# Kernel optimization log

Hardware: AMD Instinct MI355X
Metric: run time of the kernel (lower is better)

## Reference

```python
import math
import jax, jax.numpy as jnp
from jax import lax

D_MODEL = 1024
BATCH = 16
SEQ = 256
DEPTH = 2
DEC_BATCH = 8
DEC_SEQ = 1024
PAST_LEN = 512

GRID_W = 64
EPS = 1e-6
N_A_LAYERS = (DEPTH + 1) // 2
N_C_LAYERS = DEPTH // 2

MLA_HEADS = D_MODEL // 128
Q_RANK = D_MODEL // 4
KV_RANK = D_MODEL // 8
QK_NOPE = 64
QK_ROPE = 32
V_HEAD = 64
MLA_WIDTH = MLA_HEADS * V_HEAD
ATTN_SCALE = (QK_NOPE + QK_ROPE) ** -0.5
ROPE_THETA = 10000.0
Q_BLOCK = 128

CONV_WIDTH = D_MODEL // 2
CONV_K = 31

A_SPLITS = [Q_RANK, Q_RANK + KV_RANK, Q_RANK + KV_RANK + QK_ROPE,
            Q_RANK + KV_RANK + QK_ROPE + 2 * CONV_WIDTH]
A_MIX = MLA_WIDTH + CONV_WIDTH
A_IN = A_SPLITS[-1] + A_MIX

SSD_INNER = 2 * D_MODEL
SSD_HEAD_DIM = 64
SSD_HEADS = SSD_INNER // SSD_HEAD_DIM
SSD_GROUPS = 4
SSD_HPG = SSD_HEADS // SSD_GROUPS
SSD_STATE = 128
SSD_CONV_K = 5
SSD_CHUNK = 128
SSD_CONV_CH = SSD_INNER + 2 * SSD_GROUPS * SSD_STATE
C_IN = SSD_INNER + SSD_CONV_CH + 2 * SSD_HEADS


def rmsnorm(x, g):
    xf = x.astype(jnp.float32)
    y = xf * lax.rsqrt(jnp.mean(xf * xf, axis=-1, keepdims=True) + EPS)
    return (y * g.astype(jnp.float32)).astype(x.dtype)


def layernorm(x, g, b):
    xf = x.astype(jnp.float32)
    mu = jnp.mean(xf, axis=-1, keepdims=True)
    xc = xf - mu
    y = xc * lax.rsqrt(jnp.mean(xc * xc, axis=-1, keepdims=True) + EPS)
    return (y * g.astype(jnp.float32) + b.astype(jnp.float32)).astype(x.dtype)


def modulation(cond, w_mod, b_mod):
    m = jax.nn.silu(cond) @ w_mod + b_mod
    shift, scale, gate = jnp.split(m, 3, axis=-1)
    return shift[..., None, :], scale[..., None, :], gate[..., None, :]


def dwconv(x, w, b):
    k = w.shape[0]
    y = lax.conv_general_dilated(x, w[:, None, :].astype(x.dtype), window_strides=(1,),
                                 padding=[(k // 2, k // 2)],
                                 dimension_numbers=('NWC', 'WIO', 'NWC'),
                                 feature_group_count=x.shape[-1])
    return y + b


def axial_rope(length):
    rows = length // GRID_W
    row = jnp.repeat(jnp.arange(rows, dtype=jnp.float32), GRID_W)
    col = jnp.tile(jnp.arange(GRID_W, dtype=jnp.float32), rows)
    n_freq = QK_ROPE // 4
    inv = jnp.power(ROPE_THETA, -jnp.arange(n_freq, dtype=jnp.float32) / n_freq)
    ang = jnp.concatenate([row[:, None] * inv, col[:, None] * inv], axis=-1)
    return jnp.cos(ang), jnp.sin(ang)


def apply_rope(x, cos, sin):
    xf = x.astype(jnp.float32)
    x1, x2 = xf[..., 0::2], xf[..., 1::2]
    out = jnp.stack([x1 * cos - x2 * sin, x1 * sin + x2 * cos], axis=-1).reshape(x.shape)
    return out.astype(x.dtype)


def mla_attend(q_nope, q_rope, k_nope, k_rope, v):
    b, lq, h, _ = q_nope.shape
    nblk = lq // Q_BLOCK

    def to_blocks(t):
        return t.reshape(b, nblk, Q_BLOCK, *t.shape[2:]).swapaxes(0, 1)

    def one_block(qs):
        qn, qr = qs
        s = (jnp.einsum('bqhd,bkhd->bhqk', qn, k_nope, preferred_element_type=jnp.float32)
             + jnp.einsum('bqhr,bkr->bhqk', qr, k_rope, preferred_element_type=jnp.float32)) * ATTN_SCALE
        p = jax.nn.softmax(s, axis=-1).astype(v.dtype)
        return jnp.einsum('bhqk,bkhd->bqhd', p, v)

    out = lax.map(one_block, (to_blocks(q_nope), to_blocks(q_rope)))
    return out.swapaxes(0, 1).reshape(b, lq, h * V_HEAD)


def layer_a(h, w_in, g_q, g_kv, w_uq, w_uk, w_uv, conv_w, conv_b, ln_g, ln_b, w_out,
            ctx_ckv=None, ctx_krope=None):
    b, L, _ = h.shape
    u = h @ w_in
    q_lat, kv_lat, k_rope, glu, gate = jnp.split(u, A_SPLITS, axis=-1)
    ckv = rmsnorm(kv_lat, g_kv)
    q = (rmsnorm(q_lat, g_q) @ w_uq).reshape(b, L, MLA_HEADS, QK_NOPE + QK_ROPE)
    q_nope, q_rope = q[..., :QK_NOPE], q[..., QK_NOPE:]
    if ctx_ckv is None:
        ckv_all, krope_all = ckv, k_rope
    else:
        cos, sin = axial_rope(L)
        q_rope = apply_rope(q_rope, cos[:, None, :], sin[:, None, :])
        krope_all = jnp.concatenate([ctx_krope, apply_rope(k_rope, cos, sin)], axis=1)
        ckv_all = jnp.concatenate([ctx_ckv, ckv], axis=1)
    lk = ckv_all.shape[1]
    k_nope = (ckv_all @ w_uk).reshape(b, lk, MLA_HEADS, QK_NOPE)
    v = (ckv_all @ w_uv).reshape(b, lk, MLA_HEADS, V_HEAD)
    attn = mla_attend(q_nope, q_rope, k_nope, krope_all, v)
    ga, gb = jnp.split(glu, 2, axis=-1)
    cv = ga * jax.nn.sigmoid(gb)
    cv = jax.nn.silu(layernorm(dwconv(cv, conv_w, conv_b), ln_g, ln_b))
    mix = jnp.concatenate([attn, cv], axis=-1) * jax.nn.silu(gate)
    return mix @ w_out, ckv, k_rope


def ssd_scan(x, dt, a_neg, bm, cm, init):
    b, L, G, E, P = x.shape
    N = bm.shape[-1]
    nc, Q = L // SSD_CHUNK, SSD_CHUNK
    f32 = jnp.float32
    xf = x.astype(f32).reshape(b, nc, Q, G, E, P)
    bf = bm.astype(f32).reshape(b, nc, Q, G, N)
    cf = cm.astype(f32).reshape(b, nc, Q, G, N)
    dtc = dt.reshape(b, nc, Q, G, E)
    a_cum = jnp.cumsum(dtc * a_neg.reshape(G, E), axis=2)
    xdt = xf * dtc[..., None]
    seg = a_cum[:, :, :, None] - a_cum[:, :, None, :]
    causal = jnp.tril(jnp.ones((Q, Q), dtype=bool))[:, :, None, None]
    decay = jnp.exp(jnp.where(causal, seg, -jnp.inf))
    cb = jnp.einsum('bclgn,bcsgn->bclsg', cf, bf)
    y_diag = jnp.einsum('bclsg,bclsge,bcsgep->bclgep', cb, decay, xdt)
    decay_end = jnp.exp(a_cum[:, :, -1:] - a_cum)
    chunk_states = jnp.einsum('bcsgn,bcsge,bcsgep->bcgepn', bf, decay_end, xdt)
    chunk_decay = jnp.exp(a_cum[:, :, -1])

    def step(s, inp):
        st, dec = inp
        return s * dec[..., None, None] + st, s

    s0 = init.astype(f32).reshape(b, G, E, P, N)
    final, prev = lax.scan(step, s0, (chunk_states.swapaxes(0, 1), chunk_decay.swapaxes(0, 1)))
    prev = prev.swapaxes(0, 1)
    y_off = jnp.einsum('bclgn,bcgepn,bclge->bclgep', cf, prev, jnp.exp(a_cum))
    y = (y_diag + y_off).reshape(b, L, G, E, P)
    return y.astype(x.dtype), final.reshape(b, G * E, P, N)


def layer_c(h, w_in, conv_w, conv_b, dt_bias, a_log, d_skip, g_norm, w_out, init_state=None):
    b, L, _ = h.shape
    u = h @ w_in
    z, xbc, dt = jnp.split(u, [SSD_INNER, SSD_INNER + SSD_CONV_CH], axis=-1)
    xbc = jax.nn.silu(dwconv(xbc, conv_w, conv_b))
    xs, bm, cm = jnp.split(xbc, [SSD_INNER, SSD_INNER + SSD_GROUPS * SSD_STATE], axis=-1)
    xs = xs.reshape(b, L, SSD_GROUPS, SSD_HPG, SSD_HEAD_DIM)
    bm = bm.reshape(b, L, SSD_GROUPS, SSD_STATE)
    cm = cm.reshape(b, L, SSD_GROUPS, SSD_STATE)
    dt = jax.nn.softplus(dt.astype(jnp.float32).reshape(b, L, 2, SSD_HEADS) + dt_bias.astype(jnp.float32))
    a_neg = -jnp.exp(a_log.astype(jnp.float32))
    if init_state is None:
        init_state = jnp.zeros((b, 2, SSD_HEADS, SSD_HEAD_DIM, SSD_STATE), jnp.float32)
    y_f, s_f = ssd_scan(xs, dt[:, :, 0], a_neg[0], bm, cm, init_state[:, 0])
    y_b, s_b = ssd_scan(jnp.flip(xs, 1), jnp.flip(dt[:, :, 1], 1), a_neg[1],
                        jnp.flip(bm, 1), jnp.flip(cm, 1), init_state[:, 1])
    y = y_f + jnp.flip(y_b, 1) + d_skip.reshape(SSD_GROUPS, SSD_HPG, 1) * xs
    y = rmsnorm(y.reshape(b, L, SSD_INNER) * jax.nn.silu(z), g_norm)
    return y @ w_out, jnp.stack([s_f, s_b], axis=1)


def setup_inputs(seed: int = 0) -> dict:
    key = jax.random.key(seed)
    ks = iter(jax.random.split(key, 40))

    def nrm(shape, s):
        return s * jax.random.normal(next(ks), shape, jnp.float32)

    def gain(shape):
        return 1.0 + nrm(shape, 0.05)

    D = D_MODEL
    dt0 = jnp.exp(jax.random.uniform(next(ks), (N_C_LAYERS, 2, SSD_HEADS), jnp.float32,
                                     math.log(1e-3), math.log(1e-1)))
    dt_bias = dt0 + jnp.log(-jnp.expm1(-dt0))
    a_log = jnp.log(jax.random.uniform(next(ks), (N_C_LAYERS, 2, SSD_HEADS), jnp.float32, 1.0, 16.0))
    return {
        'x_prompt': nrm((BATCH, SEQ, D), 1.0),
        'x_sample': nrm((DEC_BATCH, DEC_SEQ, D), 1.0),
        'cache_ckv': nrm((DEC_BATCH, N_A_LAYERS, PAST_LEN, KV_RANK), 1.0),
        'cache_krope': nrm((DEC_BATCH, N_A_LAYERS, PAST_LEN, QK_ROPE), 1.0),
        'state_ssd': nrm((DEC_BATCH, N_C_LAYERS, 2, SSD_HEADS, SSD_HEAD_DIM, SSD_STATE), 0.5),
        'c': nrm((DEC_BATCH, D), 1.0),
        'c_ctx': nrm((D,), 1.0),
        'w_mod': nrm((DEPTH, D, 3 * D), 0.5 * D ** -0.5),
        'b_mod': nrm((DEPTH, 3 * D), 0.01),
        'g_pre': gain((DEPTH, D)),
        'g_final': gain((D,)),
        'a_w_in': nrm((N_A_LAYERS, D, A_IN), D ** -0.5),
        'a_g_q': gain((N_A_LAYERS, Q_RANK)),
        'a_g_kv': gain((N_A_LAYERS, KV_RANK)),
        'a_w_uq': nrm((N_A_LAYERS, Q_RANK, MLA_HEADS * (QK_NOPE + QK_ROPE)), Q_RANK ** -0.5),
        'a_w_uk': nrm((N_A_LAYERS, KV_RANK, MLA_HEADS * QK_NOPE), KV_RANK ** -0.5),
        'a_w_uv': nrm((N_A_LAYERS, KV_RANK, MLA_HEADS * V_HEAD), KV_RANK ** -0.5),
        'a_conv_w': nrm((N_A_LAYERS, CONV_K, CONV_WIDTH), CONV_K ** -0.5),
        'a_conv_b': nrm((N_A_LAYERS, CONV_WIDTH), 0.01),
        'a_ln_g': gain((N_A_LAYERS, CONV_WIDTH)),
        'a_ln_b': nrm((N_A_LAYERS, CONV_WIDTH), 0.01),
        'a_w_out': nrm((N_A_LAYERS, A_MIX, D), A_MIX ** -0.5),
        'c_w_in': nrm((N_C_LAYERS, D, C_IN), D ** -0.5),
        'c_conv_w': nrm((N_C_LAYERS, SSD_CONV_K, SSD_CONV_CH), SSD_CONV_K ** -0.5),
# ... rest of the reference not shown
```

## Files before the change

### kernel.hip

```cpp
#include <hip/hip_runtime.h>
#include <hip/hip_cooperative_groups.h>
#include <cstdio>
#include <cstdint>
#include <type_traits>
namespace cg = cooperative_groups;

#ifndef PF_C
#define PF_C 1
#endif
#ifndef PF_X
#define PF_X 0
#endif
#ifndef ONE_LAUNCH
#define ONE_LAUNCH 1
#endif

typedef unsigned short bf16_t;
typedef __attribute__((ext_vector_type(8))) short bf16x8;
typedef __attribute__((ext_vector_type(4))) short bf16x4;
typedef __attribute__((ext_vector_type(16))) float f32x16;
typedef __attribute__((ext_vector_type(4))) float f32x4;
typedef __attribute__((ext_vector_type(4))) unsigned u32x4;
typedef __attribute__((ext_vector_type(2))) unsigned u32x2;

// ... 478 lines not shown
};
struct EpiQ {
  DI void after_tile(int, unsigned char*) {}
  bf16_t* Q; const float* rope;
  DI void prep(int, int, unsigned char*) {}
  DI void wave_tile(const float* sT, int mr, int nc, int lane) {
    bf16_t* q = Q; const float* rp = rope;
    tile_rowwise8f(sT, lane, [=](int row, int col, f32x4 v, f32x4 w) {
      const int grow = mr + row, gcol = nc + col;
      const int c96 = gcol % 96;
      if (grow >= T_P && c96 >= 64) {
        const int pos = (grow - T_P) & 1023, ip = (c96 - 64) >> 1;
        const f32x4 cs = *(const f32x4*)(rp + (pos * 16 + ip) * 2);
        const f32x4 cs2 = *(const f32x4*)(rp + (pos * 16 + ip + 2) * 2);
        const float a0 = v.x * cs.x - v.y * cs.y, b0 = v.x * cs.y + v.y * cs.x;
        const float a1 = v.z * cs.z - v.w * cs.w, b1 = v.z * cs.w + v.w * cs.z;
        const float a2 = w.x * cs2.x - w.y * cs2.y, b2 = w.x * cs2.y + w.y * cs2.x;
        const float a3 = w.z * cs2.z - w.w * cs2.w, b3 = w.z * cs2.w + w.w * cs2.z;
        v.x = a0; v.y = b0; v.z = a1; v.w = b1; w.x = a2; w.y = b2; w.z = a3; w.w = b3;
      }
      u32x4 o; o.x = pk2(v.x, v.y); o.y = pk2(v.z, v.w); o.z = pk2(w.x, w.y); o.w = pk2(w.z, w.w);
      *(u32x4*)(q + (size_t)grow * 768 + gcol) = o;
    });
  }
};
struct EpiKV {
  DI void after_tile(int, unsigned char*) {}
  bf16_t* KN; bf16_t* VTP; bf16_t* VTS;
  DI void prep(int, int, unsigned char*) {}
  DI void wave_tile(const float* sT, int mr, int nc, int lane) {
    if (nc < 512) {
      bf16_t* kn = KN;
      tile_rowwise8(sT, lane, [=](int row, int col, u32x4 o) {
        *(u32x4*)(kn + (size_t)(mr + row) * 512 + nc + col) = o;
      });
    } else {
      const int hh = (nc - 512) >> 6;
      bf16_t* base; int Lk, key0;
      if (mr < T_P) { const int b = mr >> 8; key0 = mr & 255; Lk = 256; base = VTP + (size_t)(b * 8 + hh) * 64 * 256; }
      else { const int r2 = mr - T_P, b = r2 / 1536; key0 = r2 - b * 1536; Lk = 1536; base = VTS + (size_t)(b * 8 + hh) * 64 * 1536; }
#pragma unroll 2
      for (int it = 0; it < 8; ++it) {
        const int d = (lane >> 3) + 8 * it, k8 = (lane & 7) * 8;
        const float* sp = sT + k8 * 68 + d;
        u32x4 o;
        o.x = pk2(sp[0], sp[68]); o.y = pk2(sp[2 * 68], sp[3 * 68]); o.z = pk2(sp[4 * 68], sp[5 * 68]); o.w = pk2(sp[6 * 68], sp[7 * 68]);
        *(u32x4*)(base + (size_t)d * Lk + key0 + k8) = o;
      }
    }
  }
};
struct EpiRes {
  const float* modp; int layer; const float* xA; const float* xB; const bf16_t* xin; bf16_t* outb; float* sGate; int gate_n0;
  DI void prep(int m0, int n0, unsigned char* smem) {
    sGate = (float*)(smem + 2 * 36864);
    const int cond = cond_of_row(m0);
    __syncthreads();
    if (threadIdx.x < 128) sGate[threadIdx.x] = modp_sum(modp, layer, cond, 2048 + n0 + threadIdx.x);
    gate_n0 = n0;
  }
  template <int NIT = 16>
  DI void wave_tile(const float* sT, int mr, int nc, int lane) {
    const float* xa = xA; const float* xb = xB; const bf16_t* xi = xin; bf16_t* o = outb; const float* sg = sGate + (nc - gate_n0);
    tile_rowwise8f<NIT>(sT, lane, [=](int row, int col, f32x4 v, f32x4 w) {
      const int grow = mr + row, gcol = nc + col;
      const f32x4 g0 = *(const f32x4*)(sg + col), g1 = *(const f32x4*)(sg + col + 4);
      f32x4 x0, x1;
      if (xi != nullptr) {
        const u32x4 xw = *(const u32x4*)(xi + (size_t)grow * 1024 + gcol);
        x0.x = bflo(xw.x); x0.y = bfhi(xw.x); x0.z = bflo(xw.y); x0.w = bfhi(xw.y);
        x1.x = bflo(xw.z); x1.y = bfhi(xw.z); x1.z = bflo(xw.w); x1.w = bfhi(xw.w);
      } else {
        const float* xp = (grow < T_P) ? (xa + (size_t)grow * 1024 + gcol) : (xb + (size_t)(grow - T_P) * 1024 + gcol);
        x0 = *(const f32x4*)xp; x1 = *(const f32x4*)(xp + 4);
      }
      u32x4 r;
      r.x = pk2(x0.x + g0.x * v.x, x0.y + g0.y * v.y); r.y = pk2(x0.z + g0.z * v.z, x0.w + g0.w * v.w);
      r.z = pk2(x1.x + g1.x * w.x, x1.y + g1.y * w.y); r.w = pk2(x1.z + g1.z * w.z, x1.w + g1.w * w.w);
      *(u32x4*)(o + (size_t)grow * 1024 + gcol) = r;
    });
  }
};
struct EpiCin {
  bf16_t* Z; bf16_t* XBCR; float* DT; const float* dtb;
  DI void prep(int, int, unsigned char*) {}
  template <int NIT = 16>
  DI void wave_tile(const float* sT, int mr, int nc, int lane) {
    if (nc < 2048) {
      bf16_t* z = Z;
      tile_rowwise8<NIT>(sT, lane, [=](int row, int col, u32x4 o) {
        *(u32x4*)(z + (size_t)(mr + row) * 2048 + nc + col) = o;
      });
    } else if (nc < 5120) {
      bf16_t* x = XBCR;
      tile_rowwise8<NIT>(sT, lane, [=](int row, int col, u32x4 o) {
        *(u32x4*)(x + (size_t)(mr + row) * 3072 + (nc - 2048) + col) = o;
      });
    } else if (nc < 5184) {
      float* dt = DT; const float* b = dtb;
      tile_rowwise<NIT>(sT, lane, [=](int row, int col, f32x4 v) {
        const int c = nc - 5120 + col;
        const f32x4 bias = *(const f32x4*)(b + c);
        f32x4 r;
        { const float x = v.x + bias.x; r.x = fmaxf(x, 0.f) + log1pf(__expf(-fabsf(x))); }
        { const float x = v.y + bias.y; r.y = fmaxf(x, 0.f) + log1pf(__expf(-fabsf(x))); }
        { const float x = v.z + bias.z; r.z = fmaxf(x, 0.f) + log1pf(__expf(-fabsf(x))); }
        { const float x = v.w + bias.w; r.w = fmaxf(x, 0.f) + log1pf(__expf(-fabsf(x))); }
        *(f32x4*)(dt + (size_t)(mr + row) * 64 + c) = r;
      });
    }
  }
};

template <bool IL = false, int KH = 1, class Epi>
DI void gemm_phase(const bf16_t* A, int lda, const bf16_t* Bt, int ldb, int K, int mtiles, int ntiles, unsigned char* smem, Epi& epi) {
  if ((gridDim.x & 7) == 0 && (mtiles & 7) == 0) {
    const int xcd = blockIdx.x & 7, j = blockIdx.x >> 3, nb = gridDim.x >> 3, mper = mtiles >> 3;
    for (int idx = j; idx < mper * ntiles; idx += nb) {
      const int nt = idx / mper, mt = xcd * mper + (idx - nt * mper);
      epi.prep(mt * 128, nt * 128, smem);
      gemm_tile<Epi, 0, IL, KH>(A, lda, Bt, ldb, K, mt * 128, nt * 128, smem, epi);
    }
  } else {
    for (int t = blockIdx.x; t < mtiles * ntiles; t += gridDim.x) {
      const int mt = t / ntiles, nt = t - mt * ntiles;
      epi.prep(mt * 128, nt * 128, smem);
      gemm_tile<Epi, 0, IL, KH>(A, lda, Bt, ldb, K, mt * 128, nt * 128, smem, epi);
    }
  }
}

template <class Epi>
DI void gemm_tile_big(const bf16_t* __restrict__ A, int lda, const bf16_t* __restrict__ Bt, int ldb, int K,
                      int m0, int n0, unsigned char* smem, Epi& epi) {
  bf16_t* sA = (bf16_t*)smem;
  bf16_t* sB = sA + 256 * 32;
  constexpr int BUFE = 384 * 32;
  const int tid = threadIdx.x, lane = tid & 63, wave = tid >> 6, wm = wave >> 1, wn = wave & 1, l31 = lane & 31, hf = lane >> 5;
  const int lr = tid >> 2, lch = tid & 3;
  const bf16_t* ga = A + (size_t)(m0 + lr) * lda + lch * 8;
  const bf16_t* gb = Bt + (size_t)(n0 + lr) * ldb + lch * 8;
  const int wofs = lr * 32 + ((lch ^ ((lr >> 2) & 3)) << 3);
  const int rsw = (l31 >> 2) & 3;
  const int rofA = (wm * 128 + l31) * 32, rofB = (wn * 64 + l31) * 32;
  u32x4 ra0[4], rb0[2], ra1[4], rb1[2];
  f32x16 acc[4][2];
#pragma unroll
  for (int i = 0; i < 4; ++i)
#pragma unroll
    for (int j = 0; j < 2; ++j)
#pragma unroll
      for (int r = 0; r < 16; ++r) acc[i][j][r] = 0.f;
  const int nk = K >> 5;
#define GB_LOAD(RA, RB, KT) { _Pragma("unroll") for (int i = 0; i < 4; ++i) RA[i] = *(const u32x4*)(ga + (size_t)(64 * i) * lda + (KT) * 32); \
                              _Pragma("unroll") for (int i = 0; i < 2; ++i) RB[i] = *(const u32x4*)(gb + (size_t)(64 * i) * ldb + (KT) * 32); }
#define GB_STORE(RA, RB, SLOT) { bf16_t* nA = sA + (SLOT) * BUFE; bf16_t* nB = sB + (SLOT) * BUFE; \
                              _Pragma("unroll") for (int i = 0; i < 4; ++i) *(u32x4*)(nA + wofs + 64 * 32 * i) = RA[i]; \
                              _Pragma("unroll") for (int i = 0; i < 2; ++i) *(u32x4*)(nB + wofs + 64 * 32 * i) = RB[i]; }
#define GB_COMPUTE(SLOT) { const bf16_t* cA = sA + (SLOT) * BUFE; const bf16_t* cB = sB + (SLOT) * BUFE; _Pragma("unroll") for (int ks = 0; ks < 2; ++ks) { \
      const int co = (((ks * 2 + hf) ^ rsw) << 3); \
      bf16x8 af[4], bfr[2]; \
      _Pragma("unroll") for (int i = 0; i < 4; ++i) af[i] = *(const bf16x8*)(cA + rofA + 32 * 32 * i + co); \
      _Pragma("unroll") for (int j = 0; j < 2; ++j) bfr[j] = *(const bf16x8*)(cB + rofB + 32 * 32 * j + co); \
      __builtin_amdgcn_s_setprio(1); \
      _Pragma("unroll") for (int i = 0; i < 4; ++i) { acc[i][0] = MFMA32(bfr[0], af[i], acc[i][0]); acc[i][1] = MFMA32(bfr[1], af[i], acc[i][1]); } \
      __builtin_amdgcn_s_setprio(0); } }
  GB_LOAD(ra0, rb0, 0)
  __syncthreads();
  GB_STORE(ra0, rb0, 0)
  GB_LOAD(ra0, rb0, 1)
  if (nk > 2) GB_LOAD(ra1, rb1, 2)
  for (int kt = 0; kt < nk; kt += 2) {
    __syncthreads();
    GB_STORE(ra0, rb0, 1)
    if (kt + 3 < nk) GB_LOAD(ra0, rb0, kt + 3)
    GB_COMPUTE(0)
    __syncthreads();
    if (kt + 2 < nk) {
      GB_STORE(ra1, rb1, 0)
      if (kt + 4 < nk) GB_LOAD(ra1, rb1, kt + 4)
// ... 277 lines not shown
#pragma unroll
        for (int r = 0; r < 16; ++r) S[sub][r] = 0.f;
#pragma unroll
        for (int ks = 0; ks < 6; ++ks) {
          const bf16x8 a = *(const bf16x8*)(sK + (sub * 32 + l31) * 104 + ks * 16 + hf * 8);
          S[sub] = MFMA32(a, qf[ks], S[sub]);
        }
      }
      float mx = -INFINITY;
#pragma unroll
      for (int r = 0; r < 16; ++r) { mx = fmaxf(mx, S[0][r]); mx = fmaxf(mx, S[1][r]); }
      mx = fmaxf(mx, __shfl_xor(mx, 32));
      const float m_new = fmaxf(m_run, mx * SC);
      const float alpha = fexp2(m_run - m_new);
      m_run = m_new;
      float ps = 0.f;
#pragma unroll
      for (int sub = 0; sub < 2; ++sub)
#pragma unroll
        for (int r = 0; r < 16; ++r) { const float e = fexp2(S[sub][r] * SC - m_new); S[sub][r] = e; ps += e; }
      lsum = lsum * alpha + ps;
#pragma unroll
      for (int r = 0; r < 16; ++r) { O[0][r] *= alpha; O[1][r] *= alpha; }
#pragma unroll
      for (int sub = 0; sub < 2; ++sub)
#pragma unroll
        for (int s2 = 0; s2 < 2; ++s2) {
          u32x4 pw;
          pw.x = pk2(S[sub][8 * s2 + 0], S[sub][8 * s2 + 1]); pw.y = pk2(S[sub][8 * s2 + 2], S[sub][8 * s2 + 3]);
          pw.z = pk2(S[sub][8 * s2 + 4], S[sub][8 * s2 + 5]); pw.w = pk2(S[sub][8 * s2 + 6], S[sub][8 * s2 + 7]);
          const bf16x8 pf = __builtin_bit_cast(bf16x8, pw);
#pragma unroll
          for (int dt = 0; dt < 2; ++dt) {
            const bf16_t* vp = sV + (dt * 32 + l31) * 72 + sub * 32 + s2 * 16 + hf * 4;
            const u32x2 lo = *(const u32x2*)vp, hi = *(const u32x2*)(vp + 8);
            u32x4 aw; aw.x = lo.x; aw.y = lo.y; aw.z = hi.x; aw.w = hi.y;
            O[dt] = MFMA32(__builtin_bit_cast(bf16x8, aw), pf, O[dt]);
          }
        }
    };
    gload(0, rkA, rvA);
    __syncthreads();
    lstore(0, rkA, rvA);
    gload(1, rkA, rvA);
    gload(2, rkB, rvB);
    for (int kt = 0; kt < nkt; kt += 2) {
      __syncthreads();
      compute(0);
      lstore(1, rkA, rvA);
      if (kt + 3 < nkt) gload(kt + 3, rkA, rvA);
      __syncthreads();
      compute(1);
      if (kt + 2 < nkt) { lstore(0, rkB, rvB); if (kt + 4 < nkt) gload(kt + 4, rkB, rvB); }
    }
    lsum += __shfl_xor(lsum, 32);
    const float inv = 1.f / lsum;
    __syncthreads();
    {
      float* sT = (float*)smem + wave * (32 * 68);
#pragma unroll
      for (int dt = 0; dt < 2; ++dt)
#pragma unroll
        for (int q4 = 0; q4 < 4; ++q4) {
          f32x4 v = {O[dt][4 * q4] * inv, O[dt][4 * q4 + 1] * inv, O[dt][4 * q4 + 2] * inv, O[dt][4 * q4 + 3] * inv};
          *(f32x4*)(sT + l31 * 68 + dt * 32 + 8 * q4 + 4 * hf) = v;
        }
      const int trow0 = tok0 + wave * 32;
      tile_rowwise8f<8>(sT, lane, [=](int row, int col, f32x4 v, f32x4 w) {
        const size_t tk = (size_t)(trow0 + row);
        const u32x4 gw = *(const u32x4*)(UA + tk * 2464 + 1440 + h * 64 + col);
        u32x4 o;
        o.x = pk2(v.x * siluf(bflo(gw.x)), v.y * siluf(bfhi(gw.x)));
        o.y = pk2(v.z * siluf(bflo(gw.y)), v.w * siluf(bfhi(gw.y)));
        o.z = pk2(w.x * siluf(bflo(gw.z)), w.y * siluf(bfhi(gw.z)));
        o.w = pk2(w.z * siluf(bflo(gw.w)), w.w * siluf(bfhi(gw.w)));
        *(u32x4*)(MIX + tk * 1024 + h * 64 + col) = o;
      });
    }
  }
}

DI void phase_conv5(const Params& p) {
  const int tid = threadIdx.x;
  const bf16_t* XR = (const bf16_t*)(p.ws + WS_XBCR);
  bf16_t* XC = (bf16_t*)(p.ws + WS_XBC);
  const float* cw = p.in[23];
  const float* cb = p.in[24];
  const int c = tid * 12;
  float w[5][12], bias[12];
#pragma unroll
  for (int k = 0; k < 5; ++k)
#pragma unroll
    for (int q = 0; q < 3; ++q) {
      const f32x4 a = *(const f32x4*)(cw + k * 3072 + c + 4 * q);
      w[k][4 * q] = a.x; w[k][4 * q + 1] = a.y; w[k][4 * q + 2] = a.z; w[k][4 * q + 3] = a.w;
    }
#pragma unroll
  for (int q = 0; q < 3; ++q) {
    const f32x4 a = *(const f32x4*)(cb + c + 4 * q);
    bias[4 * q] = a.x; bias[4 * q + 1] = a.y; bias[4 * q + 2] = a.z; bias[4 * q + 3] = a.w;
  }
  for (int tile = blockIdx.x; tile < T_ALL / 8; tile += gridDim.x) {
    const int t0 = tile * 8;
    int s0, s1;
    if (t0 < T_P) { s0 = t0 & ~255; s1 = s0 + 256; } else { s0 = T_P + ((t0 - T_P) & ~1023); s1 = s0 + 1024; }
    unsigned raw[12][6];
#pragma unroll
    for (int r = 0; r < 12; ++r) {
      const int row = t0 - 2 + r;
      u32x2 u0 = {0u, 0u}; u32x4 u1 = {0u, 0u, 0u, 0u};
      if (row >= s0 && row < s1) {
        const u32x2* sp = (const u32x2*)(XR + (size_t)row * 3072 + c);
        u0 = sp[0]; const u32x2 m = sp[1], h2 = sp[2];
        u1.x = m.x; u1.y = m.y; u1.z = h2.x; u1.w = h2.y;
      }
      raw[r][0] = u0.x; raw[r][1] = u0.y; raw[r][2] = u1.x; raw[r][3] = u1.y; raw[r][4] = u1.z; raw[r][5] = u1.w;
    }
#pragma unroll
    for (int t = 0; t < 8; ++t) {
      float a[12];
#pragma unroll
      for (int e = 0; e < 12; ++e) a[e] = bias[e];
#pragma unroll
      for (int k = 0; k < 5; ++k)
#pragma unroll
        for (int d = 0; d < 6; ++d) {
          const unsigned u = raw[t + k][d];
          a[2 * d] += bflo(u) * w[k][2 * d]; a[2 * d + 1] += bfhi(u) * w[k][2 * d + 1];
        }
      u32x2 o[3];
#pragma unroll
      for (int q = 0; q < 3; ++q) { o[q].x = pk2(siluf(a[4 * q]), siluf(a[4 * q + 1])); o[q].y = pk2(siluf(a[4 * q + 2]), siluf(a[4 * q + 3])); }
      u32x2* dp = (u32x2*)(XC + (size_t)(t0 + t) * 3072 + c);
      dp[0] = o[0]; dp[1] = o[1]; dp[2] = o[2];
    }
  }
}

DI void phase_scan(const Params& p, unsigned char* smem) {
  const int tid = threadIdx.x, lane = tid & 63, wave = tid >> 6, l31 = lane & 31, hf = lane >> 5;
  bf16_t* sB = (bf16_t*)smem;
  bf16_t* sXT = sB + 128 * 136;
  bf16_t* sS = sXT + 64 * 136;
  float* sAc = (float*)(sS + 64 * 136);
  float* sDt = sAc + 128;
  float* sWg = sDt + 128;
  float* sTot = sWg + 128;
  bf16_t* sYst = (bf16_t*)(sTot + 4);
  const bf16_t* XC = (const bf16_t*)(p.ws + WS_XBC);
  const float* DT = (const float*)(p.ws + WS_DT);
  const float LOG2E = 1.4426950408889634f;
  const int lt = (blockIdx.x * 2 >= gridDim.x) ? 3 - wave : wave;
  int nb, j0, xcd;
  if ((gridDim.x & 7) == 0) { xcd = blockIdx.x & 7; j0 = blockIdx.x >> 3; nb = gridDim.x >> 3; }
  else { xcd = 0; j0 = blockIdx.x; nb = gridDim.x; }
  const int per = ((gridDim.x & 7) == 0) ? 192 : 1536;
  for (int idx = j0; idx < per; idx += nb) {
    int item;
    if ((gridDim.x & 7) == 0) item = (idx < 64) ? (xcd * 64 + idx) : (512 + xcd * 128 + (idx - 64));
    else item = idx;
    const bool smp = item < 512;
    const int it = smp ? item : item - 512;
    const int e8 = it & 7, g = (it >> 3) & 3, dir = (it >> 5) & 1, b = it >> 6, h = g * 8 + e8;
    const int L = smp ? 1024 : 256, nc = L >> 7;
    const int tokbase = smp ? (T_P + b * 1024) : (b * 256);
    const float a_neg = -fexp(p.in[26][dir * 32 + h]) * LOG2E;
    const float dsk = p.in[27][h];
    bf16_t* Y = (bf16_t*)(p.ws + (dir ? WS_YB : WS_YF));
    f32x16 accS[2];
    if (smp) {
      const float* st = p.in[4] + ((size_t)(b * 2 + dir) * 32 + h) * 8192;
#pragma unroll
      for (int pt = 0; pt < 2; ++pt)
#pragma unroll
        for (int q4 = 0; q4 < 4; ++q4) {
          const f32x4 v4 = *(const f32x4*)(st + (pt * 32 + l31) * 128 + wave * 32 + 8 * q4 + 4 * hf);
          accS[pt][4 * q4] = v4.x; accS[pt][4 * q4 + 1] = v4.y; accS[pt][4 * q4 + 2] = v4.z; accS[pt][4 * q4 + 3] = v4.w;
        }
    } else {
#pragma unroll
      for (int pt = 0; pt < 2; ++pt)
#pragma unroll
        for (int r = 0; r < 16; ++r) accS[pt][r] = 0.f;
    }
    u32x4 rB[8], rX[4]; float rdt = 0.f; bf16x8 cf[8];
    auto prefetch = [&](int c) {
#pragma unroll
      for (int i = 0; i < 8; ++i) {
        const int ch = tid + 256 * i; const int r = ch >> 4, part = ch & 15;
        const int pos = c * 128 + r; const int tok = tokbase + (dir ? (L - 1 - pos) : pos);
        rB[i] = *(const u32x4*)(XC + (size_t)tok * 3072 + 2048 + g * 128 + part * 8);
      }
#if PF_X
#pragma unroll
      for (int i = 0; i < 4; ++i) {
        const int ch = tid + 256 * i; const int r = ch & 127, part = ch >> 7;
        const int pos = c * 128 + r; const int tok = tokbase + (dir ? (L - 1 - pos) : pos);
        rX[i] = *(const u32x4*)(XC + (size_t)tok * 3072 + h * 64 + part * 8);
      }
#endif
      if (tid < 128) {
        const int pos = c * 128 + tid; const int tok = tokbase + (dir ? (L - 1 - pos) : pos);
        rdt = DT[(size_t)tok * 64 + dir * 32 + h];
      }
    };
    auto load_cf = [&](int c) {
      const int pos = c * 128 + lt * 32 + l31; const int tok = tokbase + (dir ? (L - 1 - pos) : pos);
      const bf16_t* cp = XC + (size_t)tok * 3072 + 2560 + g * 128 + hf * 8;
#pragma unroll
      for (int ks = 0; ks < 8; ++ks) cf[ks] = *(const bf16x8*)(cp + ks * 16);
    };
    prefetch(0);
#if PF_C
    load_cf(0);
#endif
    __syncthreads();
// ... 235 lines not shown
  const bf16_t* X2 = (const bf16_t*)(p.ws + WS_X2);
  const int nw = gridDim.x * 4;
  for (int row = blockIdx.x * 4 + wave; row < T_ALL; row += 2 * nw) {
    const int row2 = row + nw;
    const bool has2 = row2 < T_ALL;
    const int rb = has2 ? row2 : row;
    u32x4 a[2], b[2];
#pragma unroll
    for (int jj = 0; jj < 2; ++jj) { a[jj] = *(const u32x4*)(X2 + (size_t)row * 1024 + lane * 8 + 512 * jj); b[jj] = *(const u32x4*)(X2 + (size_t)rb * 1024 + lane * 8 + 512 * jj); }
    float va[16], vb[16]; float ss = 0.f, ss2 = 0.f;
#pragma unroll
    for (int jj = 0; jj < 2; ++jj) {
      const unsigned aw[4] = {a[jj].x, a[jj].y, a[jj].z, a[jj].w}, bw[4] = {b[jj].x, b[jj].y, b[jj].z, b[jj].w};
#pragma unroll
      for (int e = 0; e < 4; ++e) {
        va[jj * 8 + 2 * e] = bflo(aw[e]); va[jj * 8 + 2 * e + 1] = bfhi(aw[e]);
        vb[jj * 8 + 2 * e] = bflo(bw[e]); vb[jj * 8 + 2 * e + 1] = bfhi(bw[e]);
      }
    }
#pragma unroll
    for (int i = 0; i < 16; ++i) { ss += va[i] * va[i]; ss2 += vb[i] * vb[i]; }
    ss = wave_sum(ss); ss2 = wave_sum(ss2);
    const float rstd = rsqrtf(ss * (1.f / 1024.f) + 1e-6f), rstd2 = rsqrtf(ss2 * (1.f / 1024.f) + 1e-6f);
    float* yr = p.out + OUT_Y + (size_t)row * 1024;
    float* yr2 = p.out + OUT_Y + (size_t)rb * 1024;
#pragma unroll
    for (int jj = 0; jj < 2; ++jj)
#pragma unroll
      for (int hq = 0; hq < 2; ++hq) {
        const int c = lane * 8 + 512 * jj + 4 * hq;
        const f32x4 gg = *(const f32x4*)(g + c);
        const int i0 = jj * 8 + hq * 4;
        f32x4 o = {va[i0] * rstd * gg.x, va[i0 + 1] * rstd * gg.y, va[i0 + 2] * rstd * gg.z, va[i0 + 3] * rstd * gg.w};
        *(f32x4*)(yr + c) = o;
        if (has2) {
          f32x4 o2 = {vb[i0] * rstd2 * gg.x, vb[i0 + 1] * rstd2 * gg.y, vb[i0 + 2] * rstd2 * gg.z, vb[i0 + 3] * rstd2 * gg.w};
          *(f32x4*)(yr2 + c) = o2;
        }
      }
  }
}

constexpr int N_PHASES = 14;
#ifndef PHASE_ONLY
#define PHASE_ONLY -1
#endif
#define PH_EN(k) (PHASE_ONLY < 0 || PHASE_ONLY == (k))

#ifndef DUP_MASK
#define DUP_MASK 0
#endif
#define RUN_PHASE(k, ...) if (PH_EN(k) && ph_lo <= (k) && (k) < ph_hi) { if ((k) > ph_lo) xcd_barrier(xb); __VA_ARGS__ \
    if ((DUP_MASK >> (k)) & 1) { xcd_barrier(xb); __VA_ARGS__ } }

__global__ void __launch_bounds__(NTHR, 2) mega(Params p, int ph_lo, int ph_hi) {
  extern __shared__ __attribute__((aligned(16))) unsigned char smem[];
  volatile LAS unsigned* xst = (volatile LAS unsigned*)(smem + LDS_BYTES - 16);
  if (threadIdx.x == 0) { xst[0] = 0u; xst[1] = 0u; xst[2] = 0u; xst[3] = 0u; }
  __syncthreads();
  XcdBarrier xb = xcd_barrier_post((unsigned*)(p.ws + WS_BAR), xst);
  if (ph_hi > 1000) cg::this_grid().sync();
  RUN_PHASE(0, phase0(p, smem);)
  RUN_PHASE(1, phase_h(p, 0, p.in[0], p.in[1], nullptr, (bf16_t*)(p.ws + WS_H0), smem);)
  RUN_PHASE(2, {
    EpiAin e{(bf16_t*)(p.ws + WS_UA)};
    gemm_phase<true>((const bf16_t*)(p.ws + WS_H0), 1024, (const bf16_t*)(p.ws + WS_WT_AIN), 1024, 1024, 96, 20, smem, e);
  })
  RUN_PHASE(3, phase3(p, smem);)
  RUN_PHASE(4, {
    EpiQ eq{(bf16_t*)(p.ws + WS_Q), (const float*)(p.ws + WS_ROPE)};
    gemm_phase<true>((const bf16_t*)(p.ws + WS_QN), 256, (const bf16_t*)(p.ws + WS_WT_UQ), 256, 256, 96, 6, smem, eq);
    EpiKV ek{(bf16_t*)(p.ws + WS_KN), (bf16_t*)(p.ws + WS_VTP), (bf16_t*)(p.ws + WS_VTS)};
    gemm_phase<true>((const bf16_t*)(p.ws + WS_CKV), 128, (const bf16_t*)(p.ws + WS_WT_UKV), 128, 128, 128, 8, smem, ek);
  })
  RUN_PHASE(5, phase_attn(p, smem);)
  RUN_PHASE(6, {
    EpiRes e{(const float*)(p.ws + WS_MODP), 0, p.in[0], p.in[1], nullptr, (bf16_t*)(p.out + OUT_Y), nullptr, 0};
    gemm_phase<true>((const bf16_t*)(p.ws + WS_MIX), 1024, (const bf16_t*)(p.ws + WS_WT_AOUT), 1024, 1024, 96, 8, smem, e);
    if ((gridDim.x & 7) == 0 && gridDim.x == 512) { const int j = blockIdx.x >> 3; if (j >= 32) convert_c_weights(p, (j - 32) * 8 + (blockIdx.x & 7), 256, smem); }
    else convert_c_weights(p, blockIdx.x, gridDim.x, smem);
  })
  RUN_PHASE(7, phase_h(p, 1, nullptr, nullptr, (const bf16_t*)(p.out + OUT_Y), (bf16_t*)(p.ws + WS_H1), smem);)
  RUN_PHASE(8, {
    EpiCin e{(bf16_t*)(p.ws + WS_Z), (bf16_t*)(p.ws + WS_XBCR), (float*)(p.ws + WS_DT), p.in[25]};
    gemm_phase<true>((const bf16_t*)(p.ws + WS_H1), 1024, (const bf16_t*)(p.ws + WS_WT_CIN), 1024, 1024, 96, 41, smem, e);
  })
  RUN_PHASE(9, phase_conv5(p);)
  RUN_PHASE(10, phase_scan(p, smem);)
  RUN_PHASE(11, phase_combine(p);)
  RUN_PHASE(12, {
    EpiRes e{(const float*)(p.ws + WS_MODP), 1, nullptr, nullptr, (const bf16_t*)(p.out + OUT_Y), (bf16_t*)(p.ws + WS_X2), nullptr, 0};
    gemm_phase<true, 2>((const bf16_t*)(p.ws + WS_Z), 2048, (const bf16_t*)(p.ws + WS_WT_COUT), 2048, 1024, 96, 8, smem, e);
  })
  RUN_PHASE(13, phase_final(p);)
}

extern "C" void kernel_launch(void* const* d_in, const int* in_sizes, int n_in, void* d_out, int out_size,
                              void* d_ws, size_t ws_size, hipStream_t stream) {
  static int grid_blocks = 0;
  if (grid_blocks == 0) {
    if (n_in != 30 || ws_size < WS_NEED) {
      fprintf(stderr, "kernel_launch: expected 30 inputs and >= %zu B of workspace, got %d / %zu\n", (size_t)WS_NEED, n_in, ws_size);
      grid_blocks = -1; return;
    }
    int dev = 0, cus = 0, per_cu = 0;
    hipGetDevice(&dev);
    hipDeviceGetAttribute(&cus, hipDeviceAttributeMultiprocessorCount, dev);
    if (hipFuncSetAttribute((const void*)mega, hipFuncAttributeMaxDynamicSharedMemorySize, LDS_BYTES) != hipSuccess)
      fprintf(stderr, "kernel_launch: hipFuncSetAttribute failed\n");
    if (hipOccupancyMaxActiveBlocksPerMultiprocessor(&per_cu, (const void*)mega, NTHR, LDS_BYTES) != hipSuccess || per_cu < 1) {
      fprintf(stderr, "kernel_launch: occupancy query failed (%d)\n", per_cu);
      per_cu = 1;
    }
    if (per_cu > 2) per_cu = 2;
    grid_blocks = cus * per_cu;
    (void)hipGetLastError();
  }
  if (grid_blocks < 0) return;
  Params p{};
  for (int i = 0; i < 30; ++i) p.in[i] = (const float*)d_in[i];
  p.out = (float*)d_out;
  p.ws = (unsigned char*)d_ws;
#if ONE_LAUNCH
  if (hipMemsetAsync((unsigned char*)d_ws + WS_BAR, 0, XCD_BAR_WORDS * 4, stream) != hipSuccess) fprintf(stderr, "kernel_launch: memset of barrier words failed\n");
  int lo = 0, hi = N_PHASES;
  void* args[] = {&p, &lo, &hi};
  hipError_t e = hipLaunchCooperativeKernel((const void*)mega, dim3(grid_blocks), dim3(NTHR), args, LDS_BYTES, stream);
  if (e != hipSuccess) fprintf(stderr, "cooperative launch failed: %s (grid %d)\n", hipGetErrorString(e), grid_blocks);
#else
  for (int ph = 0; ph < N_PHASES; ++ph) {
    hipLaunchKernelGGL(mega, dim3(grid_blocks), dim3(NTHR), LDS_BYTES, stream, p, ph, ph + 1);
  }
#endif
}
```

Baseline: 823.3 us.

## Fuse depthwise conv into C-layer input GEMM epilogue with halo boundary pass

```diff
diff --git a/kernel.hip b/kernel.hip
--- a/kernel.hip
+++ b/kernel.hip
@@ -584,7 +584,7 @@
   }
 };
 struct EpiCin {
-  bf16_t* Z; bf16_t* XBCR; float* DT; const float* dtb;
+  bf16_t* Z; bf16_t* RAWB; bf16_t* XC; float* DT; const float* dtb; const float* cw; const float* cb;
   DI void prep(int, int, unsigned char*) {}
   template <int NIT = 16>
   DI void wave_tile(const float* sT, int mr, int nc, int lane) {
@@ -594,10 +594,48 @@
         *(u32x4*)(z + (size_t)(mr + row) * 2048 + nc + col) = o;
       });
     } else if (nc < 5120) {
-      bf16_t* x = XBCR;
-      tile_rowwise8<NIT>(sT, lane, [=](int row, int col, u32x4 o) {
-        *(u32x4*)(x + (size_t)(mr + row) * 3072 + (nc - 2048) + col) = o;
-      });
+      const int cbase = nc - 2048, col = (lane & 7) * 8, rg = lane >> 3;
+      float w[5][8], bias[8];
+#pragma unroll
+      for (int k = 0; k < 5; ++k) {
+        const f32x4 a = *(const f32x4*)(cw + k * 3072 + cbase + col), b4 = *(const f32x4*)(cw + k * 3072 + cbase + col + 4);
+        w[k][0] = a.x; w[k][1] = a.y; w[k][2] = a.z; w[k][3] = a.w; w[k][4] = b4.x; w[k][5] = b4.y; w[k][6] = b4.z; w[k][7] = b4.w;
+      }
+      {
+        const f32x4 a = *(const f32x4*)(cb + cbase + col), b4 = *(const f32x4*)(cb + cbase + col + 4);
+        bias[0] = a.x; bias[1] = a.y; bias[2] = a.z; bias[3] = a.w; bias[4] = b4.x; bias[5] = b4.y; bias[6] = b4.z; bias[7] = b4.w;
+      }
+      f32x4 win0[5], win1[5];
+#pragma unroll
+      for (int j = 0; j < 12; ++j) {
+        const int r = rg * 8 - 2 + j;
+        f32x4 v0 = {0.f, 0.f, 0.f, 0.f}, v1 = {0.f, 0.f, 0.f, 0.f};
+        if (r >= 0 && r < 64) { v0 = *(const f32x4*)(sT + r * 68 + col); v1 = *(const f32x4*)(sT + r * 68 + col + 4); }
+        win0[j % 5] = v0; win1[j % 5] = v1;
+        if (j >= 2 && j < 10 && (r < 4 || r >= 60)) {
+          const int rb = (r < 4) ? r : r - 56;
+          u32x4 o; o.x = pk2(v0.x, v0.y); o.y = pk2(v0.z, v0.w); o.z = pk2(v1.x, v1.y); o.w = pk2(v1.z, v1.w);
+          *(u32x4*)(RAWB + ((size_t)((mr >> 6) * 8 + rb)) * 3072 + cbase + col) = o;
+        }
+        if (j >= 4) {
+          const int t = j - 4, ro = rg * 8 + t;
+          if (ro >= 2 && ro <= 61) {
+            float a[8];
+#pragma unroll
+            for (int e = 0; e < 8; ++e) a[e] = bias[e];
+#pragma unroll
+            for (int k = 0; k < 5; ++k) {
+              const f32x4 x0 = win0[(t + k) % 5], x1 = win1[(t + k) % 5];
+              a[0] += x0.x * w[k][0]; a[1] += x0.y * w[k][1]; a[2] += x0.z * w[k][2]; a[3] += x0.w * w[k][3];
+              a[4] += x1.x * w[k][4]; a[5] += x1.y * w[k][5]; a[6] += x1.z * w[k][6]; a[7] += x1.w * w[k][7];
+            }
+            u32x4 o;
+            o.x = pk2(siluf(a[0]), siluf(a[1])); o.y = pk2(siluf(a[2]), siluf(a[3]));
+            o.z = pk2(siluf(a[4]), siluf(a[5])); o.w = pk2(siluf(a[6]), siluf(a[7]));
+            *(u32x4*)(XC + (size_t)(mr + ro) * 3072 + cbase + col) = o;
+          }
+        }
+      }
     } else if (nc < 5184) {
       float* dt = DT; const float* b = dtb;
       tile_rowwise<NIT>(sT, lane, [=](int row, int col, f32x4 v) {
@@ -1041,7 +1079,7 @@
 
 DI void phase_conv5(const Params& p) {
   const int tid = threadIdx.x;
-  const bf16_t* XR = (const bf16_t*)(p.ws + WS_XBCR);
+  const bf16_t* RAWB = (const bf16_t*)(p.ws + WS_XBCR);
   bf16_t* XC = (bf16_t*)(p.ws + WS_XBC);
   const float* cw = p.in[23];
   const float* cb = p.in[24];
@@ -1059,24 +1097,26 @@
     const f32x4 a = *(const f32x4*)(cb + c + 4 * q);
     bias[4 * q] = a.x; bias[4 * q + 1] = a.y; bias[4 * q + 2] = a.z; bias[4 * q + 3] = a.w;
   }
-  for (int tile = blockIdx.x; tile < T_ALL / 8; tile += gridDim.x) {
-    const int t0 = tile * 8;
+  for (int item = blockIdx.x; item < 384; item += gridDim.x) {
+    const int wt = item >> 1, side = item & 1;
+    const int row0 = wt * 64;
     int s0, s1;
-    if (t0 < T_P) { s0 = t0 & ~255; s1 = s0 + 256; } else { s0 = T_P + ((t0 - T_P) & ~1023); s1 = s0 + 1024; }
-    unsigned raw[12][6];
-#pragma unroll
-    for (int r = 0; r < 12; ++r) {
-      const int row = t0 - 2 + r;
-      u32x2 u0 = {0u, 0u}; u32x4 u1 = {0u, 0u, 0u, 0u};
-      if (row >= s0 && row < s1) {
-        const u32x2* sp = (const u32x2*)(XR + (size_t)row * 3072 + c);
-        u0 = sp[0]; const u32x2 m = sp[1], h2 = sp[2];
-        u1.x = m.x; u1.y = m.y; u1.z = h2.x; u1.w = h2.y;
-      }
-      raw[r][0] = u0.x; raw[r][1] = u0.y; raw[r][2] = u1.x; raw[r][3] = u1.y; raw[r][4] = u1.z; raw[r][5] = u1.w;
-    }
-#pragma unroll
-    for (int t = 0; t < 8; ++t) {
+    if (row0 < T_P) { s0 = row0 & ~255; s1 = s0 + 256; } else { s0 = T_P + ((row0 - T_P) & ~1023); s1 = s0 + 1024; }
+    unsigned raw[6][6];
+#pragma unroll
+    for (int r = 0; r < 6; ++r) {
+      const int grow = side ? (row0 + 60 + r) : (row0 - 2 + r);
+      u32x2 u0 = {0u, 0u}, u1 = {0u, 0u}, u2 = {0u, 0u};
+      if (grow >= s0 && grow < s1) {
+        const int tw = grow >> 6, rr = grow & 63;
+        const int rb = (rr < 4) ? rr : rr - 56;
+        const u32x2* sp = (const u32x2*)(RAWB + ((size_t)(tw * 8 + rb)) * 3072 + c);
+        u0 = sp[0]; u1 = sp[1]; u2 = sp[2];
+      }
+      raw[r][0] = u0.x; raw[r][1] = u0.y; raw[r][2] = u1.x; raw[r][3] = u1.y; raw[r][4] = u2.x; raw[r][5] = u2.y;
+    }
+#pragma unroll
+    for (int t = 0; t < 2; ++t) {
       float a[12];
 #pragma unroll
       for (int e = 0; e < 12; ++e) a[e] = bias[e];
@@ -1090,7 +1130,8 @@
       u32x2 o[3];
 #pragma unroll
       for (int q = 0; q < 3; ++q) { o[q].x = pk2(siluf(a[4 * q]), siluf(a[4 * q + 1])); o[q].y = pk2(siluf(a[4 * q + 2]), siluf(a[4 * q + 3])); }
-      u32x2* dp = (u32x2*)(XC + (size_t)(t0 + t) * 3072 + c);
+      const int orow = side ? (row0 + 62 + t) : (row0 + t);
+      u32x2* dp = (u32x2*)(XC + (size_t)orow * 3072 + c);
       dp[0] = o[0]; dp[1] = o[1]; dp[2] = o[2];
     }
   }
@@ -1492,7 +1533,7 @@
   })
   RUN_PHASE(7, phase_h(p, 1, nullptr, nullptr, (const bf16_t*)(p.out + OUT_Y), (bf16_t*)(p.ws + WS_H1), smem);)
   RUN_PHASE(8, {
-    EpiCin e{(bf16_t*)(p.ws + WS_Z), (bf16_t*)(p.ws + WS_XBCR), (float*)(p.ws + WS_DT), p.in[25]};
+    EpiCin e{(bf16_t*)(p.ws + WS_Z), (bf16_t*)(p.ws + WS_XBCR)  , (bf16_t*)(p.ws + WS_XBC), (float*)(p.ws + WS_DT), p.in[25], p.in[23], p.in[24]};
     gemm_phase<true>((const bf16_t*)(p.ws + WS_H1), 1024, (const bf16_t*)(p.ws + WS_WT_CIN), 1024, 1024, 96, 41, smem, e);
   })
   RUN_PHASE(9, phase_conv5(p);)
```

Result: faster. 805.6 us (-2.2%).
